# Optimization experiments

Hardware: AMD Instinct MI355X
Metric: run time of the kernel (lower is better)

The kernel has to match this reference:

```python
"""One inference step (DEPTH layers) of a hybrid decoder with parallel head groups per layer.

Per layer:
  h = RMSNorm(x); z = h @ w_in (one combined projection, columns split among head groups)
  group A: sliding-window (128) grouped-query softmax attention with per-head learned sinks,
           per-head RMS QK-norm, no positional encoding, banded 128-query blocks
  group B: multi-scale retention (per-head decay gamma_h = 1 - 2^(-5-h)), rotary on q/k,
           chunkwise-recurrent form, per-head RMS norm, swish output gate
  x = x + concat(A, B) @ w_out
  x = x + relu(RMSNorm(x) @ w_up)^2 @ w_down

Inputs:
  x_prompt    (BATCH, SEQ, D_MODEL)          positions 0..SEQ-1
  x_sample    (DEC_BATCH, DEC_SEQ, D_MODEL)  positions PAST_LEN..PAST_LEN+DEC_SEQ-1
  cache_k_win (DEPTH, DEC_BATCH, W, ATT_KV_HEADS, ATT_HEAD_DIM)  last W=min(WINDOW,PAST_LEN) keys (post QK-norm)
  cache_v_win (DEPTH, DEC_BATCH, W, ATT_KV_HEADS, ATT_HEAD_DIM)  last W values
  state_ret   (DEPTH, DEC_BATCH, RET_HEADS, RET_DK, RET_DV)      retention state at position PAST_LEN-1
  weights (leading DEPTH axis).
Returns tuple:
  (y_prompt (BATCH, SEQ, D_MODEL),
   y_sample (DEC_BATCH, DEC_SEQ, D_MODEL),
   new_k_win_prompt (DEPTH, BATCH, W, ATT_KV_HEADS, ATT_HEAD_DIM),
   new_v_win_prompt (DEPTH, BATCH, W, ATT_KV_HEADS, ATT_HEAD_DIM),
   new_state_ret_prompt (DEPTH, BATCH, RET_HEADS, RET_DK, RET_DV),
   new_k_win_sample (DEPTH, DEC_BATCH, W, ATT_KV_HEADS, ATT_HEAD_DIM),
   new_v_win_sample (DEPTH, DEC_BATCH, W, ATT_KV_HEADS, ATT_HEAD_DIM),
   new_state_ret_sample (DEPTH, DEC_BATCH, RET_HEADS, RET_DK, RET_DV))
"""
import jax, jax.numpy as jnp
from jax import lax

D_MODEL = 2048
BATCH = 1
SEQ = 8192
DEPTH = 1
DEC_BATCH = 128
DEC_SEQ = 1
PAST_LEN = 8192

ATT_HEADS = 16
ATT_KV_HEADS = 2
ATT_HEAD_DIM = 64
ATT_GROUP = ATT_HEADS // ATT_KV_HEADS
WINDOW = 128
BLOCK = WINDOW
RET_HEADS = 4
RET_DK = 256
RET_DV = 256
RET_CHUNK = 128
ROPE_BASE = 10000.0
D_FF = 4 * D_MODEL
EPS = 1e-6

ATT_WIDTH = ATT_HEADS * ATT_HEAD_DIM
KV_WIDTH = ATT_KV_HEADS * ATT_HEAD_DIM
RET_QK_WIDTH = RET_HEADS * RET_DK
RET_V_WIDTH = RET_HEADS * RET_DV
MIX_WIDTH = ATT_WIDTH + RET_V_WIDTH
IN_WIDTH = ATT_WIDTH + 2 * KV_WIDTH + 2 * RET_QK_WIDTH + 2 * RET_V_WIDTH
IN_SPLITS = (ATT_WIDTH,
             ATT_WIDTH + KV_WIDTH,
             ATT_WIDTH + 2 * KV_WIDTH,
             ATT_WIDTH + 2 * KV_WIDTH + RET_QK_WIDTH,
             ATT_WIDTH + 2 * KV_WIDTH + 2 * RET_QK_WIDTH,
             ATT_WIDTH + 2 * KV_WIDTH + 2 * RET_QK_WIDTH + RET_V_WIDTH)


def _rmsnorm(x, g):
    xf = x.astype(jnp.float32)
    var = jnp.mean(jnp.square(xf), axis=-1, keepdims=True)
    return (xf * lax.rsqrt(var + EPS) * g.astype(jnp.float32)).astype(x.dtype)


def _rotary(x, pos):
    half = x.shape[-1] // 2
    inv = ROPE_BASE ** (-jnp.arange(half, dtype=jnp.float32) / half)
    ang = pos.astype(jnp.float32)[:, None] * inv[None, :]
    cos = jnp.cos(ang)[None, :, None, :]
    sin = jnp.sin(ang)[None, :, None, :]
    xf = x.astype(jnp.float32)
    x1, x2 = xf[..., :half], xf[..., half:]
    return jnp.concatenate([x1 * cos - x2 * sin, x2 * cos + x1 * sin], axis=-1).astype(x.dtype)


def _sink_softmax(s, mask, sinks):
    s = jnp.where(mask, s, -jnp.inf)
    sk = sinks.astype(jnp.float32).reshape(ATT_KV_HEADS, ATT_GROUP)[:, :, None, None]
    m = jnp.maximum(jnp.max(s, axis=-1, keepdims=True), sk)
    p = jnp.exp(s - m)
    return p / (jnp.sum(p, axis=-1, keepdims=True) + jnp.exp(sk - m))


def _swa_prompt(q, k, v, sinks):
    B, L = q.shape[:2]
    nb = L // BLOCK
    qb = q.reshape(B, nb, BLOCK, ATT_KV_HEADS, ATT_GROUP, ATT_HEAD_DIM)
    kb = k.reshape(B, nb, BLOCK, ATT_KV_HEADS, ATT_HEAD_DIM)
    vb = v.reshape(B, nb, BLOCK, ATT_KV_HEADS, ATT_HEAD_DIM)
    shift = ((0, 0), (1, 0), (0, 0), (0, 0), (0, 0))
    kk = jnp.concatenate([jnp.pad(kb[:, :-1], shift), kb], axis=2)
    vv = jnp.concatenate([jnp.pad(vb[:, :-1], shift), vb], axis=2)
    s = jnp.einsum('bnikgd,bnjkd->bnkgij', qb, kk,
                   preferred_element_type=jnp.float32) * (ATT_HEAD_DIM ** -0.5)
    blk = jnp.arange(nb)[:, None]
    qpos = blk * BLOCK + jnp.arange(BLOCK)[None, :]
    kpos = (blk - 1) * BLOCK + jnp.arange(2 * BLOCK)[None, :]
    rel = qpos[:, :, None] - kpos[:, None, :]
    mask = (rel >= 0) & (rel <= WINDOW) & (kpos[:, None, :] >= 0)
    p = _sink_softmax(s, mask[None, :, None, None], sinks)
    o = jnp.einsum('bnkgij,bnjkd->bnikgd', p.astype(v.dtype), vv)
    wb = min(WINDOW, L)
    return o.reshape(B, L, ATT_WIDTH), k[:, L - wb:], v[:, L - wb:]


def _swa_decode(q, k, v, k_buf, v_buf, sinks):
    B, T = q.shape[:2]
    W = k_buf.shape[1]
    kk = jnp.concatenate([k_buf, k], axis=1)
    vv = jnp.concatenate([v_buf, v], axis=1)
    qg = q.reshape(B, T, ATT_KV_HEADS, ATT_GROUP, ATT_HEAD_DIM)
    s = jnp.einsum('btkgd,bjkd->bkgtj', qg, kk,
                   preferred_element_type=jnp.float32) * (ATT_HEAD_DIM ** -0.5)
    qpos = PAST_LEN + jnp.arange(T)
    kpos = jnp.concatenate([PAST_LEN - W + jnp.arange(W), PAST_LEN + jnp.arange(T)])
    rel = qpos[:, None] - kpos[None, :]
    mask = (rel >= 0) & (rel <= WINDOW)
    p = _sink_softmax(s, mask[None, None, None], sinks)
    o = jnp.einsum('bkgtj,bjkd->btkgd', p.astype(v.dtype), vv)
    return o.reshape(B, T, ATT_WIDTH), kk[:, T:], vv[:, T:]


def _retention(q, k, v, s0):
    B, L = q.shape[:2]
    C = RET_CHUNK if L % RET_CHUNK == 0 else L
    n = L // C
    log_g = jnp.log1p(-jnp.exp2(-5.0 - jnp.arange(RET_HEADS, dtype=jnp.float32)))
    idx = jnp.arange(C, dtype=jnp.float32)
    rel = idx[:, None] - idx[None, :]
    dmask = jnp.where(rel[None] >= 0,
                      jnp.exp(log_g[:, None, None] * jnp.maximum(rel, 0.0)[None]), 0.0)
    qc = q.reshape(B, n, C, RET_HEADS, RET_DK)
    kc = k.reshape(B, n, C, RET_HEADS, RET_DK)
    vc = v.reshape(B, n, C, RET_HEADS, RET_DV)
    att = jnp.einsum('bnihd,bnjhd->bnhij', qc, kc) * dmask
    o_intra = jnp.einsum('bnhij,bnjhv->bnihv', att, vc)
    k_dec = kc * jnp.exp(log_g[None, :] * (C - 1.0 - idx)[:, None])[None, None, :, :, None]
    kv = jnp.einsum('bnjhd,bnjhv->bnhdv', k_dec, vc)
    chunk_decay = jnp.exp(log_g * C)[:, None, None]

    def step(s, kv_n):
        return chunk_decay * s + kv_n, s

    s_final, s_prev = lax.scan(step, s0, jnp.moveaxis(kv, 1, 0))
    s_prev = jnp.moveaxis(s_prev, 0, 1)
    q_dec = qc * jnp.exp(log_g[None, :] * (idx + 1.0)[:, None])[None, None, :, :, None]
    o_inter = jnp.einsum('bnihd,bnhdv->bnihv', q_dec, s_prev)
    return (o_intra + o_inter).reshape(B, L, RET_HEADS, RET_DV), s_final


def _layer(x, pos, k_buf, v_buf, s0, ln1_g, w_in, q_norm_g, k_norm_g, attn_sinks,
           ret_norm_g, w_out, ln2_g, w_up, w_down):
    B, L, _ = x.shape
    h = _rmsnorm(x, ln1_g)
    z = h @ w_in
    aq, ak, av, rq, rk, rv, rg = jnp.split(z, IN_SPLITS, axis=-1)
    aq = _rmsnorm(aq.reshape(B, L, ATT_HEADS, ATT_HEAD_DIM), q_norm_g)
    ak = _rmsnorm(ak.reshape(B, L, ATT_KV_HEADS, ATT_HEAD_DIM), k_norm_g)
    av = av.reshape(B, L, ATT_KV_HEADS, ATT_HEAD_DIM)
    if k_buf is None:
        a_out, k_new, v_new = _swa_prompt(aq, ak, av, attn_sinks)
    else:
        a_out, k_new, v_new = _swa_decode(aq, ak, av, k_buf, v_buf, attn_sinks)
    rq = _rotary(rq.reshape(B, L, RET_HEADS, RET_DK), pos)
    rk = _rotary(rk.reshape(B, L, RET_HEADS, RET_DK), pos)
    rv = rv.reshape(B, L, RET_HEADS, RET_DV)
    r_o, s_new = _retention(rq.astype(jnp.float32),
                            rk.astype(jnp.float32) * (RET_DK ** -0.5),
                            rv.astype(jnp.float32), s0.astype(jnp.float32))
    r_o = _rmsnorm(r_o, ret_norm_g.reshape(RET_HEADS, RET_DV)).reshape(B, L, RET_V_WIDTH)
    r_out = r_o.astype(x.dtype) * jax.nn.silu(rg)
    x = x + jnp.concatenate([a_out, r_out], axis=-1) @ w_out
    h2 = _rmsnorm(x, ln2_g)
    x = x + jnp.square(jax.nn.relu(h2 @ w_up)) @ w_down
    return x, k_new, v_new, s_new.astype(x.dtype)


def setup_inputs(seed: int = 0) -> dict:
    key = jax.random.key(seed)
    ks = jax.random.split(key, 16)
    wb = min(WINDOW, PAST_LEN)
    f32 = jnp.float32
    nrm = lambda k, shape, scale: jax.random.normal(k, shape, f32) * scale
    return {
        'x_prompt': nrm(ks[0], (BATCH, SEQ, D_MODEL), 1.0),
        'x_sample': nrm(ks[1], (DEC_BATCH, DEC_SEQ, D_MODEL), 1.0),
        'cache_k_win': nrm(ks[2], (DEPTH, DEC_BATCH, wb, ATT_KV_HEADS, ATT_HEAD_DIM), 1.0),
        'cache_v_win': nrm(ks[3], (DEPTH, DEC_BATCH, wb, ATT_KV_HEADS, ATT_HEAD_DIM), 1.0),
        'state_ret': nrm(ks[4], (DEPTH, DEC_BATCH, RET_HEADS, RET_DK, RET_DV), 0.3),
        'ln1_g': 1.0 + nrm(ks[5], (DEPTH, D_MODEL), 0.02),
        'w_in': nrm(ks[6], (DEPTH, D_MODEL, IN_WIDTH), D_MODEL ** -0.5),
        'q_norm_g': 1.0 + nrm(ks[7], (DEPTH, ATT_HEAD_DIM), 0.02),
        'k_norm_g': 1.0 + nrm(ks[8], (DEPTH, ATT_HEAD_DIM), 0.02),
        'attn_sinks': nrm(ks[9], (DEPTH, ATT_HEADS), 0.5),
        'ret_norm_g': 1.0 + nrm(ks[10], (DEPTH, RET_V_WIDTH), 0.02),
        'w_out': nrm(ks[11], (DEPTH, MIX_WIDTH, D_MODEL), MIX_WIDTH ** -0.5),
        'ln2_g': 1.0 + nrm(ks[12], (DEPTH, D_MODEL), 0.02),
        'w_up': nrm(ks[13], (DEPTH, D_MODEL, D_FF), D_MODEL ** -0.5),
        'w_down': nrm(ks[14], (DEPTH, D_FF, D_MODEL), D_FF ** -0.5),
    }


def reference(x_prompt, x_sample, cache_k_win, cache_v_win, state_ret, ln1_g, w_in, q_norm_g,
              k_norm_g, attn_sinks, ret_norm_g, w_out, ln2_g, w_up, w_down):
    pos_p = jnp.arange(x_prompt.shape[1], dtype=jnp.int32)
    pos_s = PAST_LEN + jnp.arange(x_sample.shape[1], dtype=jnp.int32)
    yp, ys = x_prompt, x_sample
    kp_l, vp_l, sp_l, ks_l, vs_l, ss_l = [], [], [], [], [], []
    s0_p = jnp.zeros((x_prompt.shape[0], RET_HEADS, RET_DK, RET_DV), jnp.float32)
    for l in range(DEPTH):
        w = (ln1_g[l], w_in[l], q_norm_g[l], k_norm_g[l], attn_sinks[l], ret_norm_g[l],
             w_out[l], ln2_g[l], w_up[l], w_down[l])
        yp, kp, vp, sp = _layer(yp, pos_p, None, None, s0_p, *w)
        ys, kn, vn, sn = _layer(ys, pos_s, cache_k_win[l], cache_v_win[l], state_ret[l], *w)
        kp_l.append(kp); vp_l.append(vp); sp_l.append(sp)
        ks_l.append(kn); vs_l.append(vn); ss_l.append(sn)
    return (yp, ys, jnp.stack(kp_l), jnp.stack(vp_l), jnp.stack(sp_l),
            jnp.stack(ks_l), jnp.stack(vs_l), jnp.stack(ss_l))
```

## Files before the change

### kernel.hip

```cpp
#include <hip/hip_runtime.h>
#include <hip/hip_cooperative_groups.h>
#include <cstdio>
#include <cstdint>
namespace cg = cooperative_groups;

#ifndef DUPMASK
#define DUPMASK 0
#endif
#define DI __device__ __forceinline__
#define LAS __attribute__((address_space(3)))
typedef float f32x2 __attribute__((ext_vector_type(2)));
typedef float f32x16 __attribute__((ext_vector_type(16)));
typedef short s16x4 __attribute__((ext_vector_type(4)));
typedef unsigned u32x2 __attribute__((ext_vector_type(2)));
typedef __bf16 bf16x2v __attribute__((ext_vector_type(2)));

constexpr int DM = 2048, LP = 8192, NS = 128, MR = LP + NS  , MP = 8448  ;
constexpr int INW = 5376, FF = 8192;
constexpr int C_AQ = 0, C_AK = 1024, C_AV = 1152, C_RQ = 1280, C_RK = 2304, C_RV = 3328, C_RG = 4352;
constexpr float EPS = 1e-6f;

DI unsigned pk2(float lo, float hi) { f32x2 v = {lo, hi}; return __builtin_bit_cast(unsigned, __builtin_convertvector(v, bf16x2v)); }
DI float bflo(unsigned u) { return __uint_as_float(u << 16); }
DI float bfhi(unsigned u) { return __uint_as_float(u & 0xffff0000u); }
// ... 276 lines not shown
#pragma unroll
    for (int i = 0; i < 16; ++i) z[i] = 0.f;
    return z; }
DI float gamma_of(int h) { return 1.0f - exp2f(-5.0f - (float)h); }

constexpr size_t MiB = 1u << 20;
constexpr size_t WS_WIN = 1 * MiB;
constexpr size_t WS_WOUT = 23 * MiB;
constexpr size_t WS_WUP = 31 * MiB;
constexpr size_t WS_WDN = 63 * MiB;
constexpr size_t WS_H1 = 95 * MiB;
constexpr size_t WS_MIX = 128 * MiB;
constexpr size_t WS_PART = 161 * MiB;
constexpr size_t WS_RSTD2 = 163 * MiB;
constexpr size_t WS_Z = 164 * MiB;
constexpr size_t WS_KV = 252 * MiB;
constexpr size_t WS_SP = 316 * MiB;
constexpr size_t WS_U = 164 * MiB;
constexpr size_t WS_END = 348 * MiB;
static_assert(WS_Z + (size_t)MP * INW * 2 <= WS_KV && WS_U + (size_t)MP * FF * 2 <= WS_END && WS_H1 + (size_t)MP * DM * 2 <= WS_MIX && WS_MIX + (size_t)MP * DM * 2 <= WS_PART, "ws map");
constexpr int LDS_BYTES = 147456;

constexpr size_t O_Y = 0, O_KP = (size_t)MR * DM, O_VP = O_KP + 16384, O_SP = O_VP + 16384, O_KS = O_SP + 262144, O_VS = O_KS + 2097152, O_SS = O_VS + 2097152, O_END = O_SS + 33554432;

struct TItem { const float* W; bf16_t* WT; int K, N, item; };
DI void p0_load(const TItem& t, f32x4 (&v)[8], int lane) {
    const int nblk = t.N / 32, kb = t.item / nblk, nb = t.item % nblk, k0 = 64 * kb, n0 = 32 * nb, c = lane & 7, rr = lane >> 3;
#pragma unroll
    for (int i = 0; i < 8; ++i) v[i] = __builtin_nontemporal_load((const f32x4*)(t.W + (size_t)(k0 + 8 * i + rr) * t.N + n0 + 4 * c));
}
DI void p0_store(const TItem& t, const f32x4 (&v)[8], LAS float* scr, int lane) {
    const int nblk = t.N / 32, kb = t.item / nblk, nb = t.item % nblk, k0 = 64 * kb, n0 = 32 * nb, c = lane & 7, rr = lane >> 3;
#pragma unroll
    for (int i = 0; i < 8; ++i) { LAS float* d = scr + (8 * i + rr) * 33 + 4 * c; d[0] = v[i][0]; d[1] = v[i][1]; d[2] = v[i][2]; d[3] = v[i][3]; }
    asm volatile("s_waitcnt lgkmcnt(0)" ::: "memory");
#pragma unroll
    for (int j = 0; j < 4; ++j) { const int n = (lane >> 3) + 8 * j; const LAS float* s = scr + (8 * c) * 33 + n;
        u32x4 o; o.x = pk2(s[0 * 33], s[1 * 33]); o.y = pk2(s[2 * 33], s[3 * 33]); o.z = pk2(s[4 * 33], s[5 * 33]); o.w = pk2(s[6 * 33], s[7 * 33]);
        *(u32x4*)(t.WT + (size_t)(n0 + n) * t.K + k0 + 8 * c) = o; }
    asm volatile("s_waitcnt lgkmcnt(0)" ::: "memory");
}
struct ResIn { const float* w; bf16_t* wt; DI TItem operator()(int it) const { return TItem{w, wt, DM, INW, it}; } };
struct ResRest { const float* w_out; const float* w_up; const float* w_dn; bf16_t* WOUT; bf16_t* WUP; bf16_t* WDN;
    DI TItem operator()(int it) const { constexpr int I_OUT = (DM / 64) * (DM / 32), I_UP = (DM / 64) * (FF / 32); int r = it;
        if (r < I_OUT) return TItem{w_out, WOUT, DM, DM, r}; r -= I_OUT;
        if (r < I_UP) return TItem{w_up, WUP, DM, FF, r}; r -= I_UP;
        return TItem{w_dn, WDN, FF, DM, r}; } };
template <class Resolve>
DI void p0_convert(const Resolve R, int first, int stride, int total, LAS float* scr, int lane) {
    for (int it = first; it < total; it += 2 * stride) {
        const bool two = it + stride < total;
        const TItem t0 = R(it), t1 = R(two ? it + stride : it);
        f32x4 v0[8], v1[8];
        p0_load(t0, v0, lane);
        if (two) p0_load(t1, v1, lane);
        p0_store(t0, v0, scr, lane);
        if (two) p0_store(t1, v1, scr + 64 * 33, lane);
    }
}
DI void rms_row(const float* xrow, const float* g, bf16_t* orow, int lane) {
    f32x4 v[8]; float s = 0.f;
#pragma unroll
    for (int j = 0; j < 8; ++j) { v[j] = *((const f32x4*)xrow + lane + 64 * j); s += (v[j][0] * v[j][0] + v[j][1] * v[j][1]) + (v[j][2] * v[j][2] + v[j][3] * v[j][3]); }
    const float rstd = rsqrtf(wave_sum(s) * (1.0f / DM) + EPS);
#pragma unroll
    for (int j = 0; j < 8; ++j) { const f32x4 gg = *((const f32x4*)g + lane + 64 * j); u32x2 o; o.x = pk2(v[j][0] * rstd * gg[0], v[j][1] * rstd * gg[1]); o.y = pk2(v[j][2] * rstd * gg[2], v[j][3] * rstd * gg[3]);
        *((u32x2*)orow + lane + 64 * j) = o; }
}

DI void stage_T128x256(LAS unsigned char* img, const bf16_t* src, int tid) {
#pragma unroll
    for (int k = 0; k < 4; ++k) {
        const int it = k * 512 + tid, dgl = it & 3, tpl = (it >> 2) & 15, rest = it >> 6, dg = dgl + 4 * (rest & 7), tp = tpl + 16 * (rest >> 3);
        const bf16_t* p = src + (size_t)(2 * tp) * INW + dg * 8;
        const u32x4 a = *(const u32x4*)p, b = *(const u32x4*)(p + INW);
#pragma unroll
        for (int e = 0; e < 8; ++e) {
            const unsigned lo = (e & 1) ? (a[e >> 1] >> 16) : (a[e >> 1] & 0xffffu), hi = (e & 1) ? (b[e >> 1] & 0xffff0000u) : (b[e >> 1] << 16);
            *(LAS unsigned*)(img + (dg * 8 + e) * 264 + tp * 4) = lo | hi;
        }
    }
}

DI void ret_step1(LAS unsigned char* lds, const bf16_t* Z, float* KV, int n, int h, int tid) {
    LAS unsigned char* Kt = lds; LAS unsigned char* Vt = lds + 256 * 264;
    const int lane = tid & 63, wid = tid >> 6, r = lane & 31, hh = lane >> 5;
    stage_T128x256(Kt, Z + (size_t)(n * 128) * INW + C_RK + h * 256, tid);
    stage_T128x256(Vt, Z + (size_t)(n * 128) * INW + C_RV + h * 256, tid);
    __syncthreads();
    f32x16 acc[8];
#pragma unroll
    for (int i = 0; i < 8; ++i) acc[i] = zero16();
    const int dv0 = wid * 32;
#pragma unroll 2
    for (int s = 0; s < 8; ++s) {
        const LAS unsigned char* pa = Vt + (dv0 + r) * 264 + (16 * s + 8 * hh) * 2;
        const bf16x8 A = cat4(*(const LAS s16x4*)pa, *(const LAS s16x4*)(pa + 8));
#pragma unroll
        for (int dt = 0; dt < 8; ++dt) {
            const LAS unsigned char* pb = Kt + (dt * 32 + r) * 264 + (16 * s + 8 * hh) * 2;
            const bf16x8 B = cat4(*(const LAS s16x4*)pb, *(const LAS s16x4*)(pb + 8));
            acc[dt] = MFMA32(A, B, acc[dt]);
        }
    }
    float* out = KV + ((size_t)(n * 4 + h) * 256 + dv0) * 256;
#pragma unroll
    for (int dt = 0; dt < 8; ++dt)
#pragma unroll
        for (int i = 0; i < 16; ++i) out[(size_t)crow(i, hh) * 256 + dt * 32 + r] = acc[dt][i];
    __syncthreads();
}

DI void ret_scan(const float* KV, bf16_t* SP, float* o_state, int gt, int nthreads) {
    for (int e = gt; e < 65536; e += nthreads) {
        const int h = e >> 14, dv = (e >> 6) & 255, dk4 = (e & 63) * 4;
        const float lg = log1pf(-exp2f(-5.0f - (float)h)), Dc = __expf(128.0f * lg), c1 = __expf(127.0f * lg);
        const size_t base = ((size_t)(h * 256 + dv)) * 256 + dk4;
        f32x4 s = {0.f, 0.f, 0.f, 0.f};
        for (int n0 = 0; n0 < 64; n0 += 8) {
            f32x4 kv[8];
#pragma unroll
            for (int u = 0; u < 8; ++u) kv[u] = *(const f32x4*)(KV + (size_t)(n0 + u) * 262144 + base);
#pragma unroll
            for (int u = 0; u < 8; ++u) { u32x2 o; o.x = pk2(s[0], s[1]); o.y = pk2(s[2], s[3]); *(u32x2*)(SP + (size_t)(n0 + u) * 262144 + base) = o; s = s * Dc + kv[u] * c1; }
        }
#pragma unroll
        for (int j = 0; j < 4; ++j) o_state[((size_t)(h * 256 + dk4 + j)) * 256 + dv] = s[j];
    }
}

DI float silu_f(float x) { return x / (1.0f + __expf(-x)); }

DI void ret_step2(LAS unsigned char* lds, const bf16_t* Z, const bf16_t* SP, bf16_t* MIX, const float* rng, int n, int h, int tid) {
    LAS unsigned char* Kr = lds; LAS unsigned char* Vt = lds + 128 * 528; LAS float* red = (LAS float*)(lds + 128 * 528 + 256 * 264);
    const int lane = tid & 63, wid = tid >> 6, r = lane & 31, hh = lane >> 5;
    const bf16_t* zc = Z + (size_t)(n * 128) * INW;
#pragma unroll
    for (int k = 0; k < 8; ++k) { const int it = k * 512 + tid, row = it >> 5, c = it & 31;
        *(LAS u32x4*)(Kr + row * 528 + c * 16) = *(const u32x4*)(zc + (size_t)row * INW + C_RK + h * 256 + c * 8); }
    stage_T128x256(Vt, zc + C_RV + h * 256, tid);
    const int it_ = wid >> 1, dh = wid & 1;
    bf16x8 qf[16];
    { const bf16_t* qp = zc + (size_t)(32 * it_ + r) * INW + C_RQ + h * 256 + 8 * hh;
#pragma unroll
      for (int s = 0; s < 16; ++s) qf[s] = *(const bf16x8*)(qp + 16 * s); }
    f32x16 acc[4];
#pragma unroll
    for (int i = 0; i < 4; ++i) acc[i] = zero16();
    { const bf16_t* sp = SP + ((size_t)(n * 4 + h) * 256 + 128 * dh + r) * 256 + 8 * hh;
#pragma unroll
      for (int dt = 0; dt < 4; ++dt)
#pragma unroll
          for (int s = 0; s < 16; ++s) { const bf16x8 A = *(const bf16x8*)(sp + (size_t)dt * 32 * 256 + 16 * s); acc[dt] = MFMA32(A, qf[s], acc[dt]); } }
    const float gm = gamma_of(h);
#pragma unroll
    for (int dt = 0; dt < 4; ++dt) acc[dt] = acc[dt] * gm;
    __syncthreads();
    for (int jt = 0; jt <= it_; ++jt) {
        f32x16 X = zero16();
#pragma unroll
        for (int s = 0; s < 16; ++s) { const bf16x8 A = *(const LAS bf16x8*)(Kr + (32 * jt + r) * 528 + (16 * s + 8 * hh) * 2); X = MFMA32(A, qf[s], X); }
        if (jt == it_) {
#pragma unroll
            for (int i = 0; i < 16; ++i) X[i] = (crow(i, hh) > r) ? 0.f : X[i];
        }
#pragma unroll
        for (int s2 = 0; s2 < 2; ++s2) { const bf16x8 xs = pack8(X, s2);
#pragma unroll
            for (int dt = 0; dt < 4; ++dt) { const LAS unsigned char* pa = Vt + (128 * dh + 32 * dt + r) * 264 + (32 * jt + 16 * s2 + 4 * hh) * 2;
                const bf16x8 A = cat4(*(const LAS s16x4*)pa, *(const LAS s16x4*)(pa + 16)); acc[dt] = MFMA32(A, xs, acc[dt]); } }
    }
    float ss = 0.f;
#pragma unroll
    for (int dt = 0; dt < 4; ++dt)
#pragma unroll
        for (int i = 0; i < 16; ++i) ss += acc[dt][i] * acc[dt][i];
    ss += __shfl_xor(ss, 32);
    if (hh == 0) red[wid * 32 + r] = ss;
    __syncthreads();
    const float rstd = rsqrtf((red[wid * 32 + r] + red[(wid ^ 1) * 32 + r]) * (1.0f / 256.0f) + EPS);
    const size_t token = (size_t)n * 128 + 32 * it_ + r;
#pragma unroll
    for (int dt = 0; dt < 4; ++dt)
#pragma unroll
        for (int g4 = 0; g4 < 4; ++g4) {
            const int dv = 128 * dh + 32 * dt + 8 * g4 + 4 * hh;
            const u32x2 gz = *(const u32x2*)(Z + token * INW + C_RG + h * 256 + dv);
            const f32x4 gn = *(const f32x4*)(rng + h * 256 + dv);
            const float y0 = acc[dt][4 * g4 + 0] * rstd * gn[0] * silu_f(bflo(gz.x)), y1 = acc[dt][4 * g4 + 1] * rstd * gn[1] * silu_f(bfhi(gz.x));
            const float y2 = acc[dt][4 * g4 + 2] * rstd * gn[2] * silu_f(bflo(gz.y)), y3 = acc[dt][4 * g4 + 3] * rstd * gn[3] * silu_f(bfhi(gz.y));
            u32x2 o; o.x = pk2(y0, y1); o.y = pk2(y2, y3);
            *(u32x2*)(MIX + token * DM + 1024 + h * 256 + dv) = o;
        }
    __syncthreads();
}

DI void ret_decode_unit(LAS unsigned char* lds, const bf16_t* Z, const float* S0, float* S1, bf16_t* MIX, const float* rng, int b, int h, int tid) {
    LAS float* qv = (LAS float*)lds; LAS float* red = qv + 768;
    const int lane = tid & 63, wid = tid >> 6;
    const bf16_t* zrow = Z + (size_t)(LP + b) * INW;
    if (tid < 256) { qv[tid] = bf2f(zrow[C_RQ + h * 256 + tid]); qv[256 + tid] = bf2f(zrow[C_RK + h * 256 + tid]); qv[512 + tid] = bf2f(zrow[C_RV + h * 256 + tid]); }
    __syncthreads();
    const float gm = gamma_of(h);
    const f32x4 v4 = *(const LAS f32x4*)(qv + 512 + 4 * lane);
    f32x4 acc = {0.f, 0.f, 0.f, 0.f};
    const size_t off = ((size_t)(b * 4 + h) * 256 + wid * 32) * 256 + 4 * lane;
    const float* s0 = S0 + off; float* s1 = S1 + off;
#pragma unroll 1
    for (int rr = 0; rr < 32; rr += 8) {
        f32x4 s[8];
#pragma unroll
        for (int u = 0; u < 8; ++u) s[u] = __builtin_nontemporal_load((const f32x4*)(s0 + (size_t)(rr + u) * 256));
#pragma unroll
        for (int u = 0; u < 8; ++u) { const int dk = wid * 32 + rr + u; const float kk = qv[256 + dk], qq = qv[dk];
            const f32x4 sn = s[u] * gm + v4 * kk; __builtin_nontemporal_store(sn, (f32x4*)(s1 + (size_t)(rr + u) * 256)); acc += sn * qq; }
    }
    *(LAS f32x4*)(red + wid * 256 + 4 * lane) = acc;
    __syncthreads();
    if (wid == 0) {
        f32x4 o = {0.f, 0.f, 0.f, 0.f};
#pragma unroll
        for (int w = 0; w < 8; ++w) o += *(const LAS f32x4*)(red + w * 256 + 4 * lane);
        const float ssq = wave_sum((o[0] * o[0] + o[1] * o[1]) + (o[2] * o[2] + o[3] * o[3]));
        const float rstd = rsqrtf(ssq * (1.0f / 256.0f) + EPS);
        const u32x2 gz = *(const u32x2*)(zrow + C_RG + h * 256 + 4 * lane);
        const f32x4 gn = *(const f32x4*)(rng + h * 256 + 4 * lane);
        u32x2 y; y.x = pk2(o[0] * rstd * gn[0] * silu_f(bflo(gz.x)), o[1] * rstd * gn[1] * silu_f(bfhi(gz.x)));
        y.y = pk2(o[2] * rstd * gn[2] * silu_f(bflo(gz.y)), o[3] * rstd * gn[3] * silu_f(bfhi(gz.y)));
        *(u32x2*)(MIX + (size_t)(LP + b) * DM + 1024 + h * 256 + 4 * lane) = y;
    }
    __syncthreads();
}

DI void attn_prompt_unit(LAS unsigned char* lds, const bf16_t* Z, bf16_t* MIX, const float* gq, const float* gk, const float* sinks, float* o_k, float* o_v, int nb, int kh, int hf, int tid) {
    LAS unsigned char* Kn = lds; LAS unsigned char* Vt = lds + 256 * 144;
    const int lane = tid & 63, wid = tid >> 6, r = lane & 31, hh = lane >> 5;
    {
        const int row = tid >> 1, half = tid & 1; const int tok = (nb - 1) * 128 + row;
        u32x4 v[4];
#pragma unroll
        for (int c = 0; c < 4; ++c) v[c] = (u32x4){0u, 0u, 0u, 0u};
        if (tok >= 0) {
#pragma unroll
            for (int c = 0; c < 4; ++c) v[c] = *(const u32x4*)(Z + (size_t)tok * INW + C_AK + kh * 64 + half * 32 + c * 8);
        }
        float f[32]; float ss = 0.f;
#pragma unroll
        for (int c = 0; c < 4; ++c)
#pragma unroll
            for (int e = 0; e < 4; ++e) { f[c * 8 + 2 * e] = bflo(v[c][e]); f[c * 8 + 2 * e + 1] = bfhi(v[c][e]); }
#pragma unroll
        for (int e = 0; e < 32; ++e) ss += f[e] * f[e];
        ss += __shfl_xor(ss, 1);
        const float rstd = rsqrtf(ss * (1.0f / 64.0f) + EPS);
#pragma unroll
        for (int c = 0; c < 8; ++c) { const f32x4 g = *(const f32x4*)(gk + half * 32 + c * 4);
#pragma unroll
            for (int e = 0; e < 4; ++e) f[c * 4 + e] *= rstd * g[e]; }
#pragma unroll
        for (int c = 0; c < 4; ++c) { u32x4 w; w.x = pk2(f[c * 8], f[c * 8 + 1]); w.y = pk2(f[c * 8 + 2], f[c * 8 + 3]); w.z = pk2(f[c * 8 + 4], f[c * 8 + 5]); w.w = pk2(f[c * 8 + 6], f[c * 8 + 7]);
            *(LAS u32x4*)(Kn + row * 144 + half * 64 + c * 16) = w; }
        if (nb == 63 && hf == 0 && row >= 128) { float* o = o_k + ((size_t)(row - 128) * 2 + kh) * 64 + half * 32;
#pragma unroll
            for (int c = 0; c < 8; ++c) *(f32x4*)(o + c * 4) = (f32x4){f[c * 4], f[c * 4 + 1], f[c * 4 + 2], f[c * 4 + 3]}; }
    }
#pragma unroll
    for (int k = 0; k < 2; ++k) {
        const int it = k * 512 + tid, kpl = it & 15, dgl = (it >> 4) & 3, rest = it >> 6, dg = dgl + 4 * (rest & 1), kp = kpl + 16 * (rest >> 1);
        const int tok0 = (nb - 1) * 128 + 2 * kp;
        u32x4 a = {0u, 0u, 0u, 0u}, b = {0u, 0u, 0u, 0u};
        if (tok0 >= 0) { const bf16_t* p = Z + (size_t)tok0 * INW + C_AV + kh * 64 + dg * 8; a = *(const u32x4*)p; b = *(const u32x4*)(p + INW); }
#pragma unroll
        for (int e = 0; e < 8; ++e) {
            const unsigned lo = (e & 1) ? (a[e >> 1] >> 16) : (a[e >> 1] & 0xffffu), hi = (e & 1) ? (b[e >> 1] & 0xffff0000u) : (b[e >> 1] << 16);
            *(LAS unsigned*)(Vt + (dg * 8 + e) * 520 + kp * 4) = lo | hi;
        }
        if (nb == 63 && hf == 0 && kp >= 64) { float* o = o_v + ((size_t)(2 * kp - 128) * 2 + kh) * 64 + dg * 8;
#pragma unroll
            for (int e = 0; e < 4; ++e) { o[2 * e] = bflo(a[e]); o[2 * e + 1] = bfhi(a[e]); o[128 + 2 * e] = bflo(b[e]); o[128 + 2 * e + 1] = bfhi(b[e]); } }
    }
    __syncthreads();
    const int hq = kh * 8 + 4 * hf + (wid >> 1), qh = wid & 1;
    const float sink = sinks[hq];
#pragma unroll 1
    for (int qq = 0; qq < 2; ++qq) {
        const int qi = 2 * qh + qq; const size_t tokq = (size_t)nb * 128 + 32 * qi + r;
        bf16x8 qf[4];
        {   const bf16_t* qp = Z + tokq * INW + hq * 64 + 8 * hh;
            u32x4 raw[4]; float ss = 0.f;
#pragma unroll
            for (int s = 0; s < 4; ++s) { raw[s] = *(const u32x4*)(qp + 16 * s);
#pragma unroll
                for (int e = 0; e < 4; ++e) { const float lo = bflo(raw[s][e]), hi = bfhi(raw[s][e]); ss += lo * lo + hi * hi; } }
            ss += __shfl_xor(ss, 32);
            const float rstd = rsqrtf(ss * (1.0f / 64.0f) + EPS) * 0.125f;
#pragma unroll
            for (int s = 0; s < 4; ++s) { const f32x4 g0 = *(const f32x4*)(gq + 16 * s + 8 * hh), g1 = *(const f32x4*)(gq + 16 * s + 8 * hh + 4); u32x4 w;
// ... 114 lines not shown
}
struct SkOut { const float* xs; float* X1s; bf16_t* XGs; const float* g2;
    DI void operator()(int row, int col, f32x4 a) const { const f32x4 v = a + *(const f32x4*)(xs + (size_t)row * DM + col); *(f32x4*)(X1s + (size_t)row * DM + col) = v;
        const f32x4 g = *(const f32x4*)(g2 + col); u32x2 o; o.x = pk2(v[0] * g[0], v[1] * g[1]); o.y = pk2(v[2] * g[2], v[3] * g[3]); *(u32x2*)(XGs + (size_t)row * DM + col) = o; } };
struct SkUp { bf16_t* Us;
    DI void operator()(int row, int col, f32x4 a) const {
#pragma unroll
        for (int e = 0; e < 4; ++e) { a[e] = fmaxf(a[e], 0.f); a[e] *= a[e]; }
        u32x2 o; o.x = pk2(a[0], a[1]); o.y = pk2(a[2], a[3]); *(u32x2*)(Us + (size_t)row * FF + col) = o; } };
struct SkSlab { float* slab;
    DI void operator()(int row, int col, f32x4 a) const { *(f32x4*)(slab + (size_t)row * DM + col) = a; } };

#define RLX_AGENT __ATOMIC_RELAXED, __HIP_MEMORY_SCOPE_AGENT
#define XB_TMO      128
#define XB_XCNT(j)  (256  + 64 * (j))
#define XB_XSUB(j)  (1280 + 64 * (j))
#define XB_XGEN(j)  (2304 + 64 * (j))
#define XB_TOP      3328
#define XB_TOPGEN   3392
#define XCD_BAR_WORDS 3456
#define XB_SPIN_CAP (1u << 18)

__device__ __forceinline__ unsigned xb_ld(unsigned* p)              { return __hip_atomic_load(p, __ATOMIC_RELAXED, __HIP_MEMORY_SCOPE_AGENT); }
__device__ __forceinline__ unsigned xb_add(unsigned* p, unsigned v) { return __hip_atomic_fetch_add(p, v, __ATOMIC_RELAXED, __HIP_MEMORY_SCOPE_AGENT); }
__device__ __forceinline__ unsigned xb_xcc_id() { return (unsigned)__builtin_amdgcn_s_getreg((3 << 11) | 20) & 0xFu; }
#define XB_SPIN(cond, bar) do { unsigned _sp = 0; while (cond) { __builtin_amdgcn_s_sleep(1); \
    if ((++_sp & 255u) == 0u) { if (xb_ld(&(bar)[XB_TMO])) break; if (_sp > XB_SPIN_CAP) { atomicAdd(&(bar)[XB_TMO], 1u); break; } } } } while (0)

struct XcdBarrier {
    unsigned* bar; unsigned x;
    volatile LAS unsigned* st;
};

__device__ __forceinline__ XcdBarrier xcd_barrier_post(unsigned* bar, volatile LAS unsigned* st) {
    XcdBarrier b; b.bar = bar; b.x = xb_xcc_id(); b.st = st;
    if (threadIdx.x == 0) (void)xb_add(&bar[XB_XCNT(b.x)], 1u);
    return b;
}
__device__ __forceinline__ void xcd_barrier_complete(unsigned* bar, unsigned x, unsigned& nloc, unsigned& nx) {
    const unsigned G = gridDim.x * gridDim.y * gridDim.z;
    unsigned sum, cnt, mine, sp = 0u;
    for (;;) {
        sum = 0u; cnt = 0u; mine = 0u;
#pragma unroll
        for (unsigned j = 0; j < 16; ++j) { const unsigned c = xb_ld(&bar[XB_XCNT(j)]); sum += c; cnt += (c > 0u) ? 1u : 0u; mine = (j == x) ? c : mine; }
        if (sum == G) break;
        __builtin_amdgcn_s_sleep(1);
        if ((++sp & 255u) == 0u) { if (xb_ld(&bar[XB_TMO])) break; if (sp > XB_SPIN_CAP) { atomicAdd(&bar[XB_TMO], 1u); break; } }
    }
    nloc = mine > 0u ? mine : 1u; nx = cnt > 0u ? cnt : 1u;
}

__device__ __forceinline__ void xcd_barrier(const XcdBarrier& b) {
    asm volatile("s_waitcnt vmcnt(0)" ::: "memory");
    __syncthreads();
    if (threadIdx.x == 0) {
        unsigned* bar = b.bar;
        __builtin_amdgcn_s_waitcnt(0);
        unsigned nloc = b.st[0], nx = b.st[1];
        if (nloc == 0u) { xcd_barrier_complete(bar, b.x, nloc, nx); b.st[0] = nloc; b.st[1] = nx; }
        const unsigned old = xb_add(&bar[XB_XSUB(b.x)], 1u);
        const unsigned gen = old / nloc;
        if (old + 1u == (gen + 1u) * nloc) {
            __builtin_amdgcn_fence(__ATOMIC_RELEASE, "agent");
            asm volatile("s_waitcnt vmcnt(0)" ::: "memory");
            const unsigned og = xb_add(&bar[XB_TOP], 1u);
            const unsigned tg = og / nx;
            if (og + 1u == (tg + 1u) * nx) xb_add(&bar[XB_TOPGEN], 1u);
            else XB_SPIN(xb_ld(&bar[XB_TOPGEN]) == tg, bar);
            __builtin_amdgcn_fence(__ATOMIC_ACQUIRE, "agent");
            xb_add(&bar[XB_XGEN(b.x)], 1u);
            asm volatile("s_waitcnt vmcnt(0)" ::: "memory");
        } else {
            XB_SPIN(xb_ld(&bar[XB_XGEN(b.x)]) == gen, bar);
            __builtin_amdgcn_fence(__ATOMIC_ACQUIRE, "agent");
            asm volatile("s_waitcnt vmcnt(0)" ::: "memory");
        }
    }
    __syncthreads();
}

struct Args { const float* in[15]; float* out; unsigned char* ws; int ph_lo, ph_hi; };
constexpr int NPH = 9;

__global__ void __launch_bounds__(512, 2) fwd_kernel(Args a) {
    extern __shared__ __attribute__((aligned(16))) unsigned char lds_raw[];
    LAS unsigned char* lds = (LAS unsigned char*)lds_raw;
    cg::grid_group grid = cg::this_grid();
    const int tid = threadIdx.x, lane = tid & 63, wid = __builtin_amdgcn_readfirstlane(tid >> 6);
    const int G = gridDim.x, bx = blockIdx.x;
    unsigned char* ws = a.ws; float* out = a.out;
    const float* x_p = a.in[0]; const float* x_s = a.in[1]; const float* cache_k = a.in[2]; const float* cache_v = a.in[3]; const float* state0 = a.in[4];
    const float* ln1_g = a.in[5]; const float* w_in = a.in[6]; const float* gq = a.in[7]; const float* gk = a.in[8]; const float* sinks = a.in[9];
    const float* rng = a.in[10]; const float* w_out = a.in[11]; const float* ln2_g = a.in[12]; const float* w_up = a.in[13]; const float* w_dn = a.in[14];
    bf16_t* WIN = (bf16_t*)(ws + WS_WIN); bf16_t* WOUT = (bf16_t*)(ws + WS_WOUT); bf16_t* WUP = (bf16_t*)(ws + WS_WUP); bf16_t* WDN = (bf16_t*)(ws + WS_WDN);
    bf16_t* H1 = (bf16_t*)(ws + WS_H1); bf16_t* XG = H1; bf16_t* MIX = (bf16_t*)(ws + WS_MIX); bf16_t* Z = (bf16_t*)(ws + WS_Z); bf16_t* U = (bf16_t*)(ws + WS_U);
    float* PART = (float*)(ws + WS_PART); float* RSTD2 = (float*)(ws + WS_RSTD2); float* KV = (float*)(ws + WS_KV); bf16_t* SP = (bf16_t*)(ws + WS_SP); float* SLAB = (float*)(ws + WS_SP);
    const int lo = a.ph_lo, hi = a.ph_hi;
#define IN(k) (lo <= (k) && (k) < hi)
    volatile LAS unsigned* MISC = (volatile LAS unsigned*)(lds + LDS_BYTES - 64);
    if (tid < 16) MISC[tid] = 0u;
    __syncthreads();
    const XcdBarrier bar = xcd_barrier_post((unsigned*)ws + 1024, MISC + 8);
    if (lo > hi) grid.sync();
#define SEAM(k) do { if (IN(k) && IN((k) + 1)) xcd_barrier(bar); } while (0)

    if (IN(0)) for (int rep_ = 0; rep_ < 1 + ((DUPMASK >> 0) & 1); ++rep_) { if (rep_) xcd_barrier(bar);
        LAS float* scr = (LAS float*)(lds + wid * 17408);
        const int gw = bx * 8 + wid, NGW = G * 8;
        constexpr int I_IN = (DM / 64) * (INW / 32);
        p0_convert(ResIn{w_in, WIN}, gw, NGW, I_IN, scr, lane);
        for (int m = gw; m < MP; m += NGW) {
            if (m < MR) rms_row(m < LP ? x_p + (size_t)m * DM : x_s + (size_t)(m - LP) * DM, ln1_g, H1 + (size_t)m * DM, lane);
            else {
#pragma unroll
                for (int j = 0; j < 8; ++j) *((u32x2*)(H1 + (size_t)m * DM) + lane + 64 * j) = (u32x2){0u, 0u};
            }
        }
    }
    SEAM(0);
    if (IN(1)) for (int rep_ = 0; rep_ < 1 + ((DUPMASK >> 1) & 1); ++rep_) { if (rep_) xcd_barrier(bar);
        pg8::Gemm g{H1, WIN, MP, INW, DM}; pg8::StaticOrder S; S.init(MP, INW, G, bx);
        pg8::EpiIn E{Z};
        pg8::gemm_phase<pg8::EpiIn, pg8::StaticOrder, true, true>(lds, g, S, E);
        {
            constexpr int NT = (MP / 256) * (INW / 256); const int rounds = (NT + G - 1) / G, first_idle = NT - (rounds - 1) * G;
            const int nidle = (first_idle < G) ? (G - first_idle) : G, me = (first_idle < G) ? (bx - first_idle) : bx;
            if (me >= 0) {
                LAS float* scr = (LAS float*)(lds + wid * 17408);
                constexpr int I_OUT = (DM / 64) * (DM / 32), I_UP = (DM / 64) * (FF / 32), I_DN = (FF / 64) * (DM / 32);
                p0_convert(ResRest{w_out, w_up, w_dn, WOUT, WUP, WDN}, me * 8 + wid, nidle * 8, I_OUT + I_UP + I_DN, scr, lane);
            }
        }
    }
    SEAM(1);
    if (IN(2)) for (int rep_ = 0; rep_ < 1 + ((DUPMASK >> 2) & 1); ++rep_) { if (rep_) xcd_barrier(bar);
        for (int u = bx; u < 256; u += G) ret_step1(lds, Z, KV, u >> 2, u & 3, tid);
        for (int u = bx; u < 256; u += G) attn_prompt_unit(lds, Z, MIX, gq, gk, sinks, out + O_KP, out + O_VP, u >> 2, (u >> 1) & 1, u & 1, tid);
        for (int u = bx; u < 256; u += G) attn_decode_unit(lds, Z, cache_k, cache_v, MIX, gq, gk, sinks, out + O_KS, out + O_VS, u >> 1, u & 1, tid);
    }
    SEAM(2);
    if (IN(3)) for (int rep_ = 0; rep_ < 1 + ((DUPMASK >> 3) & 1); ++rep_) { if (rep_) xcd_barrier(bar);
        ret_scan(KV, SP, out + O_SP, bx * 512 + tid, G * 512);
        if (G == 256) {
            if (bx < 128) ret_decode_unit(lds, Z, state0, out + O_SS, MIX, rng, bx >> 2, bx & 3, tid);
            else for (int j = 0; j < 3; ++j) { const int u = 128 + 3 * (bx - 128) + j; ret_decode_unit(lds, Z, state0, out + O_SS, MIX, rng, u >> 2, u & 3, tid); }
        } else for (int u = bx; u < 512; u += G) ret_decode_unit(lds, Z, state0, out + O_SS, MIX, rng, u >> 2, u & 3, tid);
    }
    SEAM(3);
    if (IN(4)) for (int rep_ = 0; rep_ < 1 + ((DUPMASK >> 4) & 1); ++rep_) { if (rep_) xcd_barrier(bar);
        for (int u = bx; u < 256; u += G) ret_step2(lds, Z, SP, MIX, rng, u >> 2, u & 3, tid);
    }
    SEAM(4);
    if (IN(5)) for (int rep_ = 0; rep_ < 1 + ((DUPMASK >> 5) & 1); ++rep_) { if (rep_) xcd_barrier(bar);
        pg8::Gemm g{MIX, WOUT, LP, DM, DM}; pg8::StaticOrder S; S.init(LP, DM, G, bx);
        pg8::EpiOut E{x_p, x_s, out + O_Y, XG, ln2_g, PART};
        pg8::gemm_phase<pg8::EpiOut, pg8::StaticOrder, true, true>(lds, g, S, E);
        const SkOut SE{x_s, out + O_Y + (size_t)LP * DM, XG + (size_t)LP * DM, ln2_g};
        for (int u = G - 1 - bx; u < DM / 32; u += G) skinny_unit(lds, MIX + (size_t)LP * DM, WOUT, DM, u, 0, SE, tid);
    }
    SEAM(5);
    if (IN(6)) for (int rep_ = 0; rep_ < 1 + ((DUPMASK >> 6) & 1); ++rep_) { if (rep_) xcd_barrier(bar);
        for (int row = bx + G * tid; row < LP; row += G * 512) { float s = 0.f;
#pragma unroll
            for (int j = 0; j < 8; ++j) { const f32x4 p = *(const f32x4*)(PART + (size_t)row * 32 + 4 * j); s += (p[0] + p[1]) + (p[2] + p[3]); }
            RSTD2[row] = 1.0f / (s * (1.0f / DM) + EPS); }
        for (int row = LP + bx * 8 + wid; row < MR; row += G * 8) {
            const float* xr = out + O_Y + (size_t)row * DM; float s = 0.f;
#pragma unroll
            for (int j = 0; j < 8; ++j) { const f32x4 v = *((const f32x4*)xr + lane + 64 * j); s += (v[0] * v[0] + v[1] * v[1]) + (v[2] * v[2] + v[3] * v[3]); }
            s = wave_sum(s); if (lane == 0) RSTD2[row] = 1.0f / (s * (1.0f / DM) + EPS); }
        pg8::Gemm g{XG, WUP, LP, FF, DM}; pg8::StaticOrder S; S.init(LP, FF, G, bx);
        pg8::EpiUp E{U};
        pg8::gemm_phase<pg8::EpiUp, pg8::StaticOrder, true, true>(lds, g, S, E);
        const SkUp SE{U + (size_t)LP * FF};
        for (int u = bx; u < FF / 32; u += G) skinny_unit(lds, XG + (size_t)LP * DM, WUP, DM, u, 0, SE, tid);
    }
    SEAM(6);
    if (IN(7)) {
        pg8::Gemm g{U, WDN, LP, DM, FF}; pg8::StaticOrder S; S.init(LP, DM, G, bx);
        pg8::EpiDown E{out + O_Y, RSTD2};
        pg8::gemm_phase<pg8::EpiDown, pg8::StaticOrder, true, true>(lds, g, S, E);
        for (int u = bx; u < 4 * (DM / 32); u += G) { const SkSlab SE{SLAB + (size_t)(u & 3) * NS * DM}; skinny_unit(lds, U + (size_t)LP * FF, WDN, FF, u >> 2, (u & 3) * 2048, SE, tid); }
    }
    SEAM(7);
    if (IN(8)) {
        for (int e = bx * 512 + tid; e < NS * DM / 4; e += G * 512) {
            const int row = e >> 9; float* p = out + O_Y + (size_t)LP * DM + (size_t)e * 4;
            const f32x4 s = (*(const f32x4*)(SLAB + (size_t)e * 4) + *(const f32x4*)(SLAB + (size_t)NS * DM + (size_t)e * 4)) + (*(const f32x4*)(SLAB + (size_t)2 * NS * DM + (size_t)e * 4) + *(const f32x4*)(SLAB + (size_t)3 * NS * DM + (size_t)e * 4));
            *(f32x4*)p = *(const f32x4*)p + s * RSTD2[LP + row];
        }
    }
#undef IN
#undef SEAM
}

#ifndef N_LAUNCHES
#define N_LAUNCHES 1
#endif
extern "C" void kernel_launch(void* const* d_in, const int* in_sizes, int n_in, void* d_out, int out_size, void* d_ws, size_t ws_size, hipStream_t stream) {
    static int grid = 0;
    if (grid == 0) {
        if (n_in != 15 || (size_t)out_size != O_END || ws_size < WS_END) { fprintf(stderr, "kernel_launch: unexpected shapes (n_in %d out %d ws %zu)\n", n_in, out_size, ws_size); grid = -1; return; }
        int dev = 0, cus = 0, per_cu = 0;
        (void)hipGetDevice(&dev); (void)hipDeviceGetAttribute(&cus, hipDeviceAttributeMultiprocessorCount, dev);
        if (hipFuncSetAttribute((const void*)fwd_kernel, hipFuncAttributeMaxDynamicSharedMemorySize, LDS_BYTES) != hipSuccess) { fprintf(stderr, "kernel_launch: hipFuncSetAttribute failed\n"); grid = -1; return; }
        (void)hipOccupancyMaxActiveBlocksPerMultiprocessor(&per_cu, (const void*)fwd_kernel, 512, LDS_BYTES);
        (void)hipGetLastError();
        if (per_cu < 1) { fprintf(stderr, "kernel_launch: occupancy query says %d blocks per CU\n", per_cu); }
        grid = cus > 0 ? cus : 256;
    }
    if (grid < 0) return;
    if (hipMemsetAsync(d_ws, 0, 65536, stream) != hipSuccess) { fprintf(stderr, "kernel_launch: memset failed\n"); return; }
    Args a{};
    for (int i = 0; i < 15; ++i) a.in[i] = (const float*)d_in[i];
    a.out = (float*)d_out; a.ws = (unsigned char*)d_ws;
    if (N_LAUNCHES == 1) {
        a.ph_lo = 0; a.ph_hi = NPH;
        void* args[] = {&a};
        hipError_t e = hipLaunchCooperativeKernel((const void*)fwd_kernel, dim3(grid), dim3(512), args, LDS_BYTES, stream);
        if (e != hipSuccess) fprintf(stderr, "cooperative launch failed: %s (grid %d)\n", hipGetErrorString(e), grid);
    } else {
        for (int p = 0; p < NPH; ++p) { a.ph_lo = p; a.ph_hi = p + 1; hipLaunchKernelGGL(fwd_kernel, dim3(grid), dim3(512), LDS_BYTES, stream, a); }
    }
}
```

Measured before the change: 989.9 us.

## Store retention KV in bf16, rebalance phases, and move weight conversion earlier

```diff
diff --git a/kernel.hip b/kernel.hip
--- a/kernel.hip
+++ b/kernel.hip
@@ -382,7 +382,7 @@
     }
 }
 
-DI void ret_step1(LAS unsigned char* lds, const bf16_t* Z, float* KV, int n, int h, int tid) {
+DI void ret_step1(LAS unsigned char* lds, const bf16_t* Z, bf16_t* KV, int n, int h, int tid) {
     LAS unsigned char* Kt = lds; LAS unsigned char* Vt = lds + 256 * 264;
     const int lane = tid & 63, wid = tid >> 6, r = lane & 31, hh = lane >> 5;
     stage_T128x256(Kt, Z + (size_t)(n * 128) * INW + C_RK + h * 256, tid);
@@ -391,38 +391,40 @@
     f32x16 acc[8];
 #pragma unroll
     for (int i = 0; i < 8; ++i) acc[i] = zero16();
-    const int dv0 = wid * 32;
+    const int dk0 = wid * 32;
 #pragma unroll 2
     for (int s = 0; s < 8; ++s) {
-        const LAS unsigned char* pa = Vt + (dv0 + r) * 264 + (16 * s + 8 * hh) * 2;
+        const LAS unsigned char* pa = Kt + (dk0 + r) * 264 + (16 * s + 8 * hh) * 2;
         const bf16x8 A = cat4(*(const LAS s16x4*)pa, *(const LAS s16x4*)(pa + 8));
 #pragma unroll
         for (int dt = 0; dt < 8; ++dt) {
-            const LAS unsigned char* pb = Kt + (dt * 32 + r) * 264 + (16 * s + 8 * hh) * 2;
+            const LAS unsigned char* pb = Vt + (dt * 32 + r) * 264 + (16 * s + 8 * hh) * 2;
             const bf16x8 B = cat4(*(const LAS s16x4*)pb, *(const LAS s16x4*)(pb + 8));
             acc[dt] = MFMA32(A, B, acc[dt]);
         }
     }
-    float* out = KV + ((size_t)(n * 4 + h) * 256 + dv0) * 256;
+    bf16_t* out = KV + ((size_t)(n * 4 + h) * 256) * 256 + dk0 + 4 * hh;
 #pragma unroll
     for (int dt = 0; dt < 8; ++dt)
 #pragma unroll
-        for (int i = 0; i < 16; ++i) out[(size_t)crow(i, hh) * 256 + dt * 32 + r] = acc[dt][i];
-    __syncthreads();
-}
-
-DI void ret_scan(const float* KV, bf16_t* SP, float* o_state, int gt, int nthreads) {
+        for (int g4 = 0; g4 < 4; ++g4) { u32x2 o; o.x = pk2(acc[dt][4 * g4], acc[dt][4 * g4 + 1]); o.y = pk2(acc[dt][4 * g4 + 2], acc[dt][4 * g4 + 3]);
+            *(u32x2*)(out + (size_t)(dt * 32 + r) * 256 + 8 * g4) = o; }
+    __syncthreads();
+}
+
+DI void ret_scan(const bf16_t* KV, bf16_t* SP, float* o_state, int gt, int nthreads) {
     for (int e = gt; e < 65536; e += nthreads) {
         const int h = e >> 14, dv = (e >> 6) & 255, dk4 = (e & 63) * 4;
         const float lg = log1pf(-exp2f(-5.0f - (float)h)), Dc = __expf(128.0f * lg), c1 = __expf(127.0f * lg);
         const size_t base = ((size_t)(h * 256 + dv)) * 256 + dk4;
         f32x4 s = {0.f, 0.f, 0.f, 0.f};
-        for (int n0 = 0; n0 < 64; n0 += 8) {
-            f32x4 kv[8];
-#pragma unroll
-            for (int u = 0; u < 8; ++u) kv[u] = *(const f32x4*)(KV + (size_t)(n0 + u) * 262144 + base);
-#pragma unroll
-            for (int u = 0; u < 8; ++u) { u32x2 o; o.x = pk2(s[0], s[1]); o.y = pk2(s[2], s[3]); *(u32x2*)(SP + (size_t)(n0 + u) * 262144 + base) = o; s = s * Dc + kv[u] * c1; }
+        for (int n0 = 0; n0 < 64; n0 += 32) {
+            u32x2 q[32];
+#pragma unroll
+            for (int u = 0; u < 32; ++u) q[u] = *(const u32x2*)(KV + (size_t)(n0 + u) * 262144 + base);
+#pragma unroll
+            for (int u = 0; u < 32; ++u) { u32x2 o; o.x = pk2(s[0], s[1]); o.y = pk2(s[2], s[3]); *(u32x2*)(SP + (size_t)(n0 + u) * 262144 + base) = o;
+                const f32x4 kv = {bflo(q[u].x), bfhi(q[u].x), bflo(q[u].y), bfhi(q[u].y)}; s = s * Dc + kv * c1; }
         }
 #pragma unroll
         for (int j = 0; j < 4; ++j) o_state[((size_t)(h * 256 + dk4 + j)) * 256 + dv] = s[j];
@@ -447,14 +449,7 @@
     f32x16 acc[4];
 #pragma unroll
     for (int i = 0; i < 4; ++i) acc[i] = zero16();
-    { const bf16_t* sp = SP + ((size_t)(n * 4 + h) * 256 + 128 * dh + r) * 256 + 8 * hh;
-#pragma unroll
-      for (int dt = 0; dt < 4; ++dt)
-#pragma unroll
-          for (int s = 0; s < 16; ++s) { const bf16x8 A = *(const bf16x8*)(sp + (size_t)dt * 32 * 256 + 16 * s); acc[dt] = MFMA32(A, qf[s], acc[dt]); } }
     const float gm = gamma_of(h);
-#pragma unroll
-    for (int dt = 0; dt < 4; ++dt) acc[dt] = acc[dt] * gm;
     __syncthreads();
     for (int jt = 0; jt <= it_; ++jt) {
         f32x16 X = zero16();
@@ -470,6 +465,26 @@
             for (int dt = 0; dt < 4; ++dt) { const LAS unsigned char* pa = Vt + (128 * dh + 32 * dt + r) * 264 + (32 * jt + 16 * s2 + 4 * hh) * 2;
                 const bf16x8 A = cat4(*(const LAS s16x4*)pa, *(const LAS s16x4*)(pa + 16)); acc[dt] = MFMA32(A, xs, acc[dt]); } }
     }
+    { const float ig = 1.0f / gm;
+#pragma unroll
+      for (int dt = 0; dt < 4; ++dt) acc[dt] = acc[dt] * ig; }
+    __syncthreads();
+    { const bf16_t* spg = SP + (size_t)(n * 4 + h) * 65536;
+#pragma unroll 1
+      for (int k0 = 0; k0 < 16; k0 += 4) {
+          u32x4 spr[4];
+#pragma unroll
+          for (int k = 0; k < 4; ++k) { const int it = (k0 + k) * 512 + tid; spr[k] = *(const u32x4*)(spg + (size_t)(it >> 5) * 256 + (it & 31) * 8); }
+#pragma unroll
+          for (int k = 0; k < 4; ++k) { const int it = (k0 + k) * 512 + tid; *(LAS u32x4*)(lds + (it >> 5) * 528 + (it & 31) * 16) = spr[k]; }
+      } }
+    __syncthreads();
+#pragma unroll
+    for (int dt = 0; dt < 4; ++dt)
+#pragma unroll
+        for (int s = 0; s < 16; ++s) { const bf16x8 A = *(const LAS bf16x8*)(lds + (128 * dh + 32 * dt + r) * 528 + (16 * s + 8 * hh) * 2); acc[dt] = MFMA32(A, qf[s], acc[dt]); }
+#pragma unroll
+    for (int dt = 0; dt < 4; ++dt) acc[dt] = acc[dt] * gm;
     float ss = 0.f;
 #pragma unroll
     for (int dt = 0; dt < 4; ++dt)
@@ -507,12 +522,12 @@
     const size_t off = ((size_t)(b * 4 + h) * 256 + wid * 32) * 256 + 4 * lane;
     const float* s0 = S0 + off; float* s1 = S1 + off;
 #pragma unroll 1
-    for (int rr = 0; rr < 32; rr += 8) {
-        f32x4 s[8];
-#pragma unroll
-        for (int u = 0; u < 8; ++u) s[u] = __builtin_nontemporal_load((const f32x4*)(s0 + (size_t)(rr + u) * 256));
-#pragma unroll
-        for (int u = 0; u < 8; ++u) { const int dk = wid * 32 + rr + u; const float kk = qv[256 + dk], qq = qv[dk];
+    for (int rr = 0; rr < 32; rr += 16) {
+        f32x4 s[16];
+#pragma unroll
+        for (int u = 0; u < 16; ++u) s[u] = __builtin_nontemporal_load((const f32x4*)(s0 + (size_t)(rr + u) * 256));
+#pragma unroll
+        for (int u = 0; u < 16; ++u) { const int dk = wid * 32 + rr + u; const float kk = qv[256 + dk], qq = qv[dk];
             const f32x4 sn = s[u] * gm + v4 * kk; __builtin_nontemporal_store(sn, (f32x4*)(s1 + (size_t)(rr + u) * 256)); acc += sn * qq; }
     }
     *(LAS f32x4*)(red + wid * 256 + 4 * lane) = acc;
@@ -793,6 +808,7 @@
 
 struct Args { const float* in[15]; float* out; unsigned char* ws; int ph_lo, ph_hi; };
 constexpr int NPH = 9;
+constexpr int NP0_REST = 7424;
 
 __global__ void __launch_bounds__(512, 2) fwd_kernel(Args a) {
     extern __shared__ __attribute__((aligned(16))) unsigned char lds_raw[];
@@ -806,7 +822,7 @@
     const float* rng = a.in[10]; const float* w_out = a.in[11]; const float* ln2_g = a.in[12]; const float* w_up = a.in[13]; const float* w_dn = a.in[14];
     bf16_t* WIN = (bf16_t*)(ws + WS_WIN); bf16_t* WOUT = (bf16_t*)(ws + WS_WOUT); bf16_t* WUP = (bf16_t*)(ws + WS_WUP); bf16_t* WDN = (bf16_t*)(ws + WS_WDN);
     bf16_t* H1 = (bf16_t*)(ws + WS_H1); bf16_t* XG = H1; bf16_t* MIX = (bf16_t*)(ws + WS_MIX); bf16_t* Z = (bf16_t*)(ws + WS_Z); bf16_t* U = (bf16_t*)(ws + WS_U);
-    float* PART = (float*)(ws + WS_PART); float* RSTD2 = (float*)(ws + WS_RSTD2); float* KV = (float*)(ws + WS_KV); bf16_t* SP = (bf16_t*)(ws + WS_SP); float* SLAB = (float*)(ws + WS_SP);
+    float* PART = (float*)(ws + WS_PART); float* RSTD2 = (float*)(ws + WS_RSTD2); bf16_t* KV = (bf16_t*)(ws + WS_KV); bf16_t* SP = (bf16_t*)(ws + WS_SP); float* SLAB = (float*)(ws + WS_SP);
     const int lo = a.ph_lo, hi = a.ph_hi;
 #define IN(k) (lo <= (k) && (k) < hi)
     volatile LAS unsigned* MISC = (volatile LAS unsigned*)(lds + LDS_BYTES - 64);
@@ -821,6 +837,7 @@
         const int gw = bx * 8 + wid, NGW = G * 8;
         constexpr int I_IN = (DM / 64) * (INW / 32);
         p0_convert(ResIn{w_in, WIN}, gw, NGW, I_IN, scr, lane);
+        p0_convert(ResRest{w_out, w_up, w_dn, WOUT, WUP, WDN}, gw, NGW, NP0_REST, scr, lane);
         for (int m = gw; m < MP; m += NGW) {
             if (m < MR) rms_row(m < LP ? x_p + (size_t)m * DM : x_s + (size_t)(m - LP) * DM, ln1_g, H1 + (size_t)m * DM, lane);
             else {
@@ -840,27 +857,27 @@
             if (me >= 0) {
                 LAS float* scr = (LAS float*)(lds + wid * 17408);
                 constexpr int I_OUT = (DM / 64) * (DM / 32), I_UP = (DM / 64) * (FF / 32), I_DN = (FF / 64) * (DM / 32);
-                p0_convert(ResRest{w_out, w_up, w_dn, WOUT, WUP, WDN}, me * 8 + wid, nidle * 8, I_OUT + I_UP + I_DN, scr, lane);
+                p0_convert(ResRest{w_out, w_up, w_dn, WOUT, WUP, WDN}, NP0_REST + me * 8 + wid, nidle * 8, I_OUT + I_UP + I_DN, scr, lane);
             }
         }
     }
     SEAM(1);
     if (IN(2)) for (int rep_ = 0; rep_ < 1 + ((DUPMASK >> 2) & 1); ++rep_) { if (rep_) xcd_barrier(bar);
+        if (bx & 1) for (int u = bx; u < 256; u += G) ret_decode_unit(lds, Z, state0, out + O_SS, MIX, rng, u >> 2, u & 3, tid);
         for (int u = bx; u < 256; u += G) ret_step1(lds, Z, KV, u >> 2, u & 3, tid);
-        for (int u = bx; u < 256; u += G) attn_prompt_unit(lds, Z, MIX, gq, gk, sinks, out + O_KP, out + O_VP, u >> 2, (u >> 1) & 1, u & 1, tid);
-        for (int u = bx; u < 256; u += G) attn_decode_unit(lds, Z, cache_k, cache_v, MIX, gq, gk, sinks, out + O_KS, out + O_VS, u >> 1, u & 1, tid);
+        if (!(bx & 1)) for (int u = bx; u < 256; u += G) ret_decode_unit(lds, Z, state0, out + O_SS, MIX, rng, u >> 2, u & 3, tid);
     }
     SEAM(2);
     if (IN(3)) for (int rep_ = 0; rep_ < 1 + ((DUPMASK >> 3) & 1); ++rep_) { if (rep_) xcd_barrier(bar);
-        ret_scan(KV, SP, out + O_SP, bx * 512 + tid, G * 512);
-        if (G == 256) {
-            if (bx < 128) ret_decode_unit(lds, Z, state0, out + O_SS, MIX, rng, bx >> 2, bx & 3, tid);
-            else for (int j = 0; j < 3; ++j) { const int u = 128 + 3 * (bx - 128) + j; ret_decode_unit(lds, Z, state0, out + O_SS, MIX, rng, u >> 2, u & 3, tid); }
-        } else for (int u = bx; u < 512; u += G) ret_decode_unit(lds, Z, state0, out + O_SS, MIX, rng, u >> 2, u & 3, tid);
+        if (tid < 256) ret_scan(KV, SP, out + O_SP, bx * 256 + tid, G * 256);
+        if (bx & 1) for (int u = bx; u < 256; u += G) attn_decode_unit(lds, Z, cache_k, cache_v, MIX, gq, gk, sinks, out + O_KS, out + O_VS, u >> 1, u & 1, tid);
+        for (int u = 256 + bx; u < 512; u += G) ret_decode_unit(lds, Z, state0, out + O_SS, MIX, rng, u >> 2, u & 3, tid);
+        if (!(bx & 1)) for (int u = bx; u < 256; u += G) attn_decode_unit(lds, Z, cache_k, cache_v, MIX, gq, gk, sinks, out + O_KS, out + O_VS, u >> 1, u & 1, tid);
     }
     SEAM(3);
     if (IN(4)) for (int rep_ = 0; rep_ < 1 + ((DUPMASK >> 4) & 1); ++rep_) { if (rep_) xcd_barrier(bar);
         for (int u = bx; u < 256; u += G) ret_step2(lds, Z, SP, MIX, rng, u >> 2, u & 3, tid);
+        for (int u = bx; u < 256; u += G) attn_prompt_unit(lds, Z, MIX, gq, gk, sinks, out + O_KP, out + O_VP, u >> 2, (u >> 1) & 1, u & 1, tid);
     }
     SEAM(4);
     if (IN(5)) for (int rep_ = 0; rep_ < 1 + ((DUPMASK >> 5) & 1); ++rep_) { if (rep_) xcd_barrier(bar);
```

Measured after the change: 964.6 us. 2.5% less time.
